# Kernel optimization log

Measured on AMD Instinct MI355X. Metric: run time of the kernel, lower is better.

## Reference

```python
import jax, jax.numpy as jnp
from jax import lax
import numpy as np

D_MODEL = 4096
BATCH = 1
SEQ = 8192
DEPTH = 2

N_BRANCH = 4
BRANCH_W = D_MODEL // 4
MLSTM_HEADS = 8
MLSTM_DH = BRANCH_W // MLSTM_HEADS
MLSTM_CHUNK = 128
GMLP_GROUPS = 8
GMLP_GW = BRANCH_W // GMLP_GROUPS
GMLP_CHUNK = 128
RGLRU_BLOCKS = 8
RGLRU_BW = BRANCH_W // RGLRU_BLOCKS
RGLRU_CONV = 4
RGLRU_C = 8.0
SCONV_K = 3
EPS = 1e-6

SPLIT_SIZES = (
    5 * BRANCH_W + 2 * MLSTM_HEADS,
    3 * BRANCH_W,
    2 * BRANCH_W,
    4 * BRANCH_W,
    N_BRANCH * D_MODEL,
)
SPLIT_POINTS = tuple(int(p) for p in np.cumsum(SPLIT_SIZES)[:-1])
PROJ_W = sum(SPLIT_SIZES)


def rms_norm(x, w):
    xf = x.astype(jnp.float32)
    y = xf * lax.rsqrt(jnp.mean(xf * xf, axis=-1, keepdims=True) + EPS)
    return (y * w.astype(jnp.float32)).astype(x.dtype)


def layer_norm(x, w, b):
    xf = x.astype(jnp.float32)
    mu = jnp.mean(xf, axis=-1, keepdims=True)
    xc = xf - mu
    var = jnp.mean(xc * xc, axis=-1, keepdims=True)
    return (xc * lax.rsqrt(var + EPS) * w.astype(jnp.float32) + b.astype(jnp.float32)).astype(x.dtype)


def causal_dwconv(x, w):
    K = w.shape[0]
    S = x.shape[1]
    xp = jnp.pad(x, ((0, 0), (K - 1, 0), (0, 0)))
    y = xp[:, 0:S] * w[0]
    for k in range(1, K):
        y = y + xp[:, k:k + S] * w[k]
    return y


def mlstm_chunkwise(q, k, v, i_pre, f_pre):
    B, S, NH, DH = q.shape
    L = MLSTM_CHUNK
    NC = S // L
    k = k * (DH ** -0.5)
    lf = jax.nn.log_sigmoid(f_pre)

    def to_chunks(t):
        return t.reshape(B, NC, L, NH, DH).transpose(1, 0, 3, 2, 4)

    def gate_chunks(t):
        return t.reshape(B, NC, L, NH).transpose(1, 0, 3, 2)

    tril = jnp.tril(jnp.ones((L, L), dtype=bool))

    def step(carry, xs):
        C, n, m = carry
        qc, kc, vc, ic, fc = xs
        b = jnp.cumsum(fc, axis=-1)
        inter = b + m[..., None]
        dmat = jnp.where(tril, b[..., :, None] - b[..., None, :] + ic[..., None, :], -jnp.inf)
        m_t = jnp.maximum(inter, jnp.max(dmat, axis=-1))
        w_intra = jnp.exp(dmat - m_t[..., None])
        w_inter = jnp.exp(inter - m_t)
        scores = jnp.einsum('bhtd,bhsd->bhts', qc, kc) * w_intra
        num = jnp.einsum('bhts,bhse->bhte', scores, vc) + w_inter[..., None] * jnp.einsum('bhed,bhtd->bhte', C, qc)
        den = jnp.sum(scores, axis=-1) + w_inter * jnp.einsum('bhd,bhtd->bht', n, qc)
        h = num / jnp.maximum(jnp.abs(den), jnp.exp(-m_t))[..., None]
        b_last = b[..., -1]
        w_src = b_last[..., None] - b + ic
        m_new = jnp.maximum(b_last + m, jnp.max(w_src, axis=-1))
        decay = jnp.exp(b_last + m - m_new)
        ws = jnp.exp(w_src - m_new[..., None])
        C_new = decay[..., None, None] * C + jnp.einsum('bhs,bhse,bhsd->bhed', ws, vc, kc)
        n_new = decay[..., None] * n + jnp.einsum('bhs,bhsd->bhd', ws, kc)
        return (C_new, n_new, m_new), h

    init = (jnp.zeros((B, NH, DH, DH), jnp.float32),
            jnp.zeros((B, NH, DH), jnp.float32),
            jnp.zeros((B, NH), jnp.float32))
    xs = (to_chunks(q), to_chunks(k), to_chunks(v), gate_chunks(i_pre), gate_chunks(lf))
    _, h = lax.scan(step, init, xs)
    return h.transpose(1, 0, 3, 2, 4).reshape(B, S, NH * DH)


def rglru_scan(x, r_pre, i_pre, a_param):
    xf = x.astype(jnp.float32)
    r = jax.nn.sigmoid(r_pre.astype(jnp.float32))
    ig = jax.nn.sigmoid(i_pre.astype(jnp.float32))
    log_a = -RGLRU_C * r * jax.nn.softplus(-a_param.astype(jnp.float32))
    a = jnp.exp(log_a)
    mult = jnp.sqrt(-jnp.expm1(2.0 * log_a))
    first = (jnp.arange(x.shape[1]) == 0)[None, :, None]
    mult = jnp.where(first, 1.0, mult)
    bx = mult * ig * xf

    def combine(lhs, rhs):
        a1, b1 = lhs
        a2, b2 = rhs
        return a1 * a2, a2 * b1 + b2

    _, h = lax.associative_scan(combine, (a, bx), axis=1)
    return h.astype(x.dtype)


def hybrid_layer(x, pre_w, post_w, w_in, mlstm_gate_bias, mlstm_norm_w, gmlp_ln_w, gmlp_ln_b,
                 gmlp_w_s, gmlp_b_s, rglru_conv_w, rglru_conv_b, rglru_w_gate, rglru_b_gate,
                 rglru_a_param, sconv_w, w_branch, w_out):
    B, S, _ = x.shape
    h = rms_norm(x, pre_w)
    proj = h @ w_in
    p_a, p_b, p_c, p_d, p_g = jnp.split(proj, SPLIT_POINTS, axis=-1)

    q, k, v, o, z_a = jnp.split(p_a[..., :5 * BRANCH_W], 5, axis=-1)
    gates = p_a[..., 5 * BRANCH_W:].astype(jnp.float32) + mlstm_gate_bias.astype(jnp.float32)
    i_pre, f_pre = gates[..., :MLSTM_HEADS], gates[..., MLSTM_HEADS:]
    heads = lambda t: t.astype(jnp.float32).reshape(B, S, MLSTM_HEADS, MLSTM_DH)
    y_a = mlstm_chunkwise(heads(q), heads(k), heads(v), i_pre, f_pre)
    y_a = rms_norm(y_a.reshape(B, S, MLSTM_HEADS, MLSTM_DH),
                   mlstm_norm_w.reshape(MLSTM_HEADS, MLSTM_DH)).reshape(B, S, BRANCH_W)
    y_a = (y_a * jax.nn.sigmoid(o.astype(jnp.float32))).astype(x.dtype) * jax.nn.silu(z_a)

    u, vg, z_b = jnp.split(p_b, 3, axis=-1)
    vg = layer_norm(vg, gmlp_ln_w, gmlp_ln_b).reshape(B, S // GMLP_CHUNK, GMLP_CHUNK, GMLP_GROUPS, GMLP_GW)
    w_causal = jnp.tril(gmlp_w_s)
    sp = jnp.einsum('gts,bnsgc->bntgc', w_causal, vg) + gmlp_b_s.T[None, None, :, :, None]
    y_b = u * sp.reshape(B, S, BRANCH_W) * jax.nn.silu(z_b)

    xc, z_c = jnp.split(p_c, 2, axis=-1)
    xc = causal_dwconv(xc, rglru_conv_w) + rglru_conv_b
    gt = jnp.einsum('bsnc,ncd->bsnd', xc.reshape(B, S, RGLRU_BLOCKS, RGLRU_BW), rglru_w_gate)
    r_pre = gt[..., :RGLRU_BW].reshape(B, S, BRANCH_W) + rglru_b_gate[:BRANCH_W]
    ri_pre = gt[..., RGLRU_BW:].reshape(B, S, BRANCH_W) + rglru_b_gate[BRANCH_W:]
    y_c = rglru_scan(xc, r_pre, ri_pre, rglru_a_param) * jax.nn.silu(z_c)

    bg, cg, xd, z_d = jnp.split(p_d, 4, axis=-1)
    y_d = bg * causal_dwconv(cg * xd, sconv_w) * jax.nn.silu(z_d)

    ys = jnp.stack([y_a, y_b, y_c, y_d], axis=2)
    branch = jnp.einsum('bsgc,gcd->bsgd', ys, w_branch)
    gate = jax.nn.sigmoid(p_g.reshape(B, S, N_BRANCH, D_MODEL))
    merged = jnp.einsum('bsgd,bsgd->bsd', gate, branch)
    out = merged @ w_out
    return x + rms_norm(out, post_w)


def setup_inputs(seed: int = 0) -> dict:
    key = jax.random.key(seed)
    ks = jax.random.split(key, 20)
    f32 = jnp.float32
    nrm = lambda k, shape, s: jax.random.normal(k, shape, f32) * s
    x = jax.random.normal(ks[0], (BATCH, SEQ, D_MODEL), f32)
    pre_w = 1.0 + nrm(ks[1], (DEPTH, D_MODEL), 0.1)
    post_w = 1.0 + nrm(ks[2], (DEPTH, D_MODEL), 0.1)
    w_in = nrm(ks[3], (DEPTH, D_MODEL, PROJ_W), D_MODEL ** -0.5)
    f_bias = jnp.linspace(3.0, 6.0, MLSTM_HEADS, dtype=f32)
    mlstm_gate_bias = jnp.concatenate([
        nrm(ks[4], (DEPTH, MLSTM_HEADS), 0.1),
        f_bias[None, :] + nrm(ks[5], (DEPTH, MLSTM_HEADS), 0.1)], axis=-1)
    mlstm_norm_w = 1.0 + nrm(ks[6], (DEPTH, BRANCH_W), 0.1)
    gmlp_ln_w = 1.0 + nrm(ks[7], (DEPTH, BRANCH_W), 0.1)
    gmlp_ln_b = nrm(ks[8], (DEPTH, BRANCH_W), 0.01)
    gmlp_w_s = nrm(ks[9], (DEPTH, GMLP_GROUPS, GMLP_CHUNK, GMLP_CHUNK), GMLP_CHUNK ** -0.5)
    gmlp_b_s = 1.0 + nrm(ks[10], (DEPTH, GMLP_GROUPS, GMLP_CHUNK), 0.1)
    rglru_conv_w = nrm(ks[11], (DEPTH, RGLRU_CONV, BRANCH_W), RGLRU_CONV ** -0.5)
    rglru_conv_b = nrm(ks[12], (DEPTH, BRANCH_W), 0.01)
    rglru_w_gate = nrm(ks[13], (DEPTH, RGLRU_BLOCKS, RGLRU_BW, 2 * RGLRU_BW), RGLRU_BW ** -0.5)
    rglru_b_gate = nrm(ks[14], (DEPTH, 2 * BRANCH_W), 0.01)
    u = jax.random.uniform(ks[15], (DEPTH, BRANCH_W), f32, 0.9, 0.999)
    s = u ** (1.0 / RGLRU_C)
    rglru_a_param = jnp.log(s) - jnp.log1p(-s)
    sconv_w = nrm(ks[16], (DEPTH, SCONV_K, BRANCH_W), SCONV_K ** -0.5)
    w_branch = nrm(ks[17], (DEPTH, N_BRANCH, BRANCH_W, D_MODEL), BRANCH_W ** -0.5)
    w_out = nrm(ks[18], (DEPTH, D_MODEL, D_MODEL), D_MODEL ** -0.5)
    return {'x': x, 'pre_w': pre_w, 'post_w': post_w, 'w_in': w_in,
            'mlstm_gate_bias': mlstm_gate_bias, 'mlstm_norm_w': mlstm_norm_w,
            'gmlp_ln_w': gmlp_ln_w, 'gmlp_ln_b': gmlp_ln_b, 'gmlp_w_s': gmlp_w_s, 'gmlp_b_s': gmlp_b_s,
            'rglru_conv_w': rglru_conv_w, 'rglru_conv_b': rglru_conv_b, 'rglru_w_gate': rglru_w_gate,
            'rglru_b_gate': rglru_b_gate, 'rglru_a_param': rglru_a_param, 'sconv_w': sconv_w,
            'w_branch': w_branch, 'w_out': w_out}


def reference(x, pre_w, post_w, w_in, mlstm_gate_bias, mlstm_norm_w, gmlp_ln_w, gmlp_ln_b,
              gmlp_w_s, gmlp_b_s, rglru_conv_w, rglru_conv_b, rglru_w_gate, rglru_b_gate,
              rglru_a_param, sconv_w, w_branch, w_out):
    for l in range(DEPTH):
        x = hybrid_layer(x, pre_w[l], post_w[l], w_in[l], mlstm_gate_bias[l], mlstm_norm_w[l],
                         gmlp_ln_w[l], gmlp_ln_b[l], gmlp_w_s[l], gmlp_b_s[l], rglru_conv_w[l],
                         rglru_conv_b[l], rglru_w_gate[l], rglru_b_gate[l], rglru_a_param[l],
                         sconv_w[l], w_branch[l], w_out[l])
    return x
```

## Files before the change

kernel.hip:

```cpp
#include <hip/hip_runtime.h>
#include <cstdio>
#include <cstdint>

#define LAS __attribute__((address_space(3)))
#define GAS __attribute__((address_space(1)))
typedef unsigned short bf16_t;
typedef short bf16x8 __attribute__((ext_vector_type(8)));
typedef short bf16x4 __attribute__((ext_vector_type(4)));
typedef float f32x4 __attribute__((ext_vector_type(4)));
typedef float f32x2 __attribute__((ext_vector_type(2)));
typedef unsigned u32x4 __attribute__((ext_vector_type(4)));
typedef unsigned u32x2 __attribute__((ext_vector_type(2)));
typedef LAS unsigned char lds_u8;

constexpr int DM = 4096, SEQ = 8192, DEPTH = 2, BW = 1024, NHEAD = 8, LCH = 128, NCH = 64;
constexpr int PROJ_W = 30736, NP = 30720;
constexpr int C_Q = 0, C_K = 1024, C_V = 2048, C_O = 3072, C_ZA = 4096, C_U = 5120, C_VG = 6144, C_ZB = 7168, C_XC = 8192, C_ZC = 9216,
              C_BG = 10240, C_CG = 11264, C_XD = 12288, C_ZD = 13312, C_G = 14336;
constexpr float EPS = 1e-6f;

constexpr size_t MiB = 1u << 20;
constexpr size_t WS_CTL = 0, CTL_ZERO_BYTES = 1 * MiB;
constexpr size_t WS_WIN = 16 * MiB;
constexpr size_t WIN_L = (size_t)NP * DM * 2;
constexpr size_t WS_WBR = 496 * MiB;
constexpr size_t WS_WOUT = 560 * MiB;
constexpr size_t WSQ_L = (size_t)DM * DM * 2;
constexpr size_t WS_WG = 624 * MiB;
constexpr size_t WS_GWT = 625 * MiB;
constexpr size_t WS_RWT = 626 * MiB;
constexpr size_t WS_H = 640 * MiB;
constexpr size_t WS_PROJ = 704 * MiB;
constexpr size_t WS_YS = 1184 * MiB;
constexpr size_t WS_MERGED = 1248 * MiB;
constexpr size_t WS_OUT = 1312 * MiB;
constexpr size_t WS_X1 = 1440 * MiB;
constexpr size_t WS_SS = 1568 * MiB;
// ... 101 lines not shown
namespace pg8 {
constexpr int BM = 256, BK = 64, HALF = 128, HTB = HALF * BK * 2, STAGE_BYTES = 8 * HTB, NXCD = 8, WGM = 8;
__host__ __device__ __forceinline__ int lds_byte(int r, int c) { const int st = (r >> 4) * 2 + (c >> 5), rr = r & 15, cc = c & 31, ob = rr * 64 + cc * 2; return st * 1024 + (ob ^ (((ob >> 9) & 1) << 5)); }
__host__ __device__ __forceinline__ void stage_rc(int b, int& R, int& C) { const int st = b / 1024, sb = b % 1024, swz = sb ^ (((sb >> 9) & 1) << 5); R = (st >> 1) * 16 + swz / 64; C = (st & 1) * 32 + (swz % 64) / 2; }
__host__ __device__ __forceinline__ int perm32(int rho) { const int n = rho >> 4, i = rho & 15; return 8 * (i >> 2) + 4 * n + (i & 3); }

struct Unit { int pm, pn, g; };
struct Gemm { const bf16_t* A; const bf16_t* Bt; int lda, ldb, K; };

struct StaticOrder {
    int nM, nN, nwg, G, c, gdiv;
    __device__ void init(int M, int N, int G_, int c_, int gdiv_) { nM = M / BM; nN = N / BM; nwg = nM * nN; G = G_; c = c_; gdiv = gdiv_; }
    __device__ bool next(int i, Unit& u) const {
        const int ti = i / gdiv; u.g = i - ti * gdiv;
        const long L = (long)ti * G + c; if (L >= nwg) return false;
        int wgid = (int)L; { const int q = nwg / NXCD, r = nwg % NXCD, xcd = wgid % NXCD, off = wgid / NXCD; wgid = (xcd < r ? xcd * (q + 1) : r * (q + 1) + (xcd - r) * q) + off; }
        const int nig = WGM * nN, gid = wgid / nig, fm = gid * WGM, gsz = (nM - fm) < WGM ? (nM - fm) : WGM;
        u.pm = fm + ((wgid % nig) % gsz); u.pn = (wgid % nig) / gsz; return true;
    }
};


struct EpiProj {
    static constexpr bool PERM = true;
    bf16_t* O;
    __device__ __forceinline__ void operator()(const f32x4 (&acc)[2][2][4][2], const Unit& u, int wr, int wc, int fr, int fq) const {
        const int row0 = u.pm * BM + wr * 64 + fr, col0 = u.pn * BM + wc * 32 + 8 * fq;
        const int seg = u.pn >> 2;
        const int mode = (seg == 3 || seg >= 14) ? 1 : ((seg == 4 || seg == 7 || seg == 9 || seg == 13) ? 2 : 0);
#pragma unroll
        for (int ai = 0; ai < 2; ++ai)
#pragma unroll
            for (int m = 0; m < 4; ++m) { bf16_t* rowp = O + (size_t)(row0 + ai * HALF + m * 16) * NP + col0;
#pragma unroll
                for (int bj = 0; bj < 2; ++bj) { f32x4 v0 = acc[ai][bj][m][0], v1 = acc[ai][bj][m][1];
                    if (mode != 0) {
#pragma unroll
                        for (int j = 0; j < 4; ++j) { const float s0 = sigmoidf_(v0[j]), s1 = sigmoidf_(v1[j]); v0[j] = (mode == 1) ? s0 : v0[j] * s0; v1[j] = (mode == 1) ? s1 : v1[j] * s1; }
                    }
                    u32x4 w; w.x = cvt_pk_bf16(v0[0], v0[1]); w.y = cvt_pk_bf16(v0[2], v0[3]); w.z = cvt_pk_bf16(v1[0], v1[1]); w.w = cvt_pk_bf16(v1[2], v1[3]);
                    *(u32x4*)(rowp + bj * HALF) = w; } }
    }
};
struct EpiMerge {
    static constexpr bool PERM = true;
    const bf16_t* G; float* M32; bf16_t* MERGED;
    __device__ __forceinline__ void operator()(const f32x4 (&acc)[2][2][4][2], const Unit& u, int wr, int wc, int fr, int fq) const {
        const int row0 = u.pm * BM + wr * 64 + fr, col0 = u.pn * BM + wc * 32 + 8 * fq;
        const int g = u.g;
#pragma unroll
        for (int ai = 0; ai < 2; ++ai)
#pragma unroll
            for (int m = 0; m < 4; ++m) { const size_t r = (size_t)(row0 + ai * HALF + m * 16);
#pragma unroll
                for (int bj = 0; bj < 2; ++bj) { const int c = col0 + bj * HALF;
                    const u32x4 gw = *(const u32x4*)(G + r * NP + (size_t)g * DM + c);
                    float gf[8]; unpack8(gw, gf);
                    f32x4 v0 = acc[ai][bj][m][0], v1 = acc[ai][bj][m][1];
                    v0[0] *= gf[0]; v0[1] *= gf[1]; v0[2] *= gf[2]; v0[3] *= gf[3]; v1[0] *= gf[4]; v1[1] *= gf[5]; v1[2] *= gf[6]; v1[3] *= gf[7];
                    float* mp = M32 + r * DM + c;
                    if (g > 0) { v0 += *(const f32x4*)mp; v1 += *(const f32x4*)(mp + 4); }
                    if (g < 3) { *(f32x4*)mp = v0; *(f32x4*)(mp + 4) = v1; }
                    else { u32x4 w; w.x = cvt_pk_bf16(v0[0], v0[1]); w.y = cvt_pk_bf16(v0[2], v0[3]); w.z = cvt_pk_bf16(v1[0], v1[1]); w.w = cvt_pk_bf16(v1[2], v1[3]);
                        *(u32x4*)(MERGED + r * DM + c) = w; } }
                asm volatile("" ::: "memory"); }
    }
};
struct EpiOut {
    static constexpr bool PERM = false;
    float* OUT; float* SS;
    __device__ __forceinline__ void operator()(const f32x4 (&acc)[2][2][4][2], const Unit& u, int wr, int wc, int fr, int fq) const {
        const int row0 = u.pm * BM + wr * 64 + fr, col0 = u.pn * BM + wc * 32 + 4 * fq;
#pragma unroll
        for (int ai = 0; ai < 2; ++ai)
#pragma unroll
            for (int m = 0; m < 4; ++m) { const size_t r = (size_t)(row0 + ai * HALF + m * 16); float* rowp = OUT + r * DM + col0; float q = 0.f;
#pragma unroll
                for (int bj = 0; bj < 2; ++bj)
#pragma unroll
                    for (int n = 0; n < 2; ++n) { const f32x4 v = acc[ai][bj][m][n]; *(f32x4*)(rowp + bj * HALF + n * 16) = v; q += (v[0] * v[0] + v[1] * v[1]) + (v[2] * v[2] + v[3] * v[3]); }
                q += __shfl_xor(q, 16); q += __shfl_xor(q, 32);
                if (fq == 0) SS[r * 64 + u.pn * 4 + wc] = q; }
    }
};

template <class Epi>
__device__ __forceinline__ void gemm_phase(lds_u8* lds, const Gemm g, const StaticOrder& S, const Epi& E) {
    int tid = threadIdx.x; asm volatile("" : "+v"(tid));
    const int wid = __builtin_amdgcn_readfirstlane(tid >> 6), lane = tid & 63, wr = wid >> 2, wc = wid & 3, fr = lane & 15, fq = lane >> 4;
    const int K = g.K, nt = K / BK;
    unsigned voffA[2], voffB[2];
#pragma unroll
    for (int i = 0; i < 2; ++i) { int R, C; stage_rc(tid * 16 + i * 8192, R, C); const int Rb = Epi::PERM ? ((R & ~31) + perm32(R & 31)) : R;
        voffA[i] = (unsigned)(R * g.lda + C) * 2u; voffB[i] = (unsigned)(Rb * g.ldb + C) * 2u; }
// ... 32 lines not shown
    PG8_WAIT_V(2); PG8_BAR;
    PG8_STAGE(PG8_SB(1, 0), cB + kstep, voffB); PG8_STAGE(PG8_SA(1, 0), cA + kstep, voffA); PG8_STAGE(PG8_SB(1, 1), cB + hstepB + kstep, voffB);
    PG8_WAIT_V(6); PG8_BAR;
    for (;;) {
        const bool has_next = S.next(ui + 1, nxt);
        const char* nA = has_next ? (const char*)g.A + (size_t)nxt.pm * tstepA + (size_t)nxt.g * K * 2 : cA; const char* nB = has_next ? (const char*)g.Bt + (size_t)nxt.pn * tstepB + (size_t)nxt.g * K * 2 : cB;
        for (int t = 0; t < nt; t += 2) {
            const bool last = (t == nt - 2);
            const char* a1 = cA + (size_t)(t + 1) * kstep;
            const char* a2 = last ? nA : cA + (size_t)(t + 2) * kstep; const char* b2 = last ? nB : cB + (size_t)(t + 2) * kstep;
            const char* a3 = a2 + kstep; const char* b3 = b2 + kstep;
            PG8_LDB(B0, 0, 0); PG8_LDB(B1, 0, 1); PG8_SCHED; PG8_LDA(At, 0, 0); PG8_STAGE(PG8_SA(1, 1), a1 + hstepA, voffA);
            PG8_WAIT_V(8); PG8_WAIT_L(0); PG8_BAR; PG8_MMA(0, 0, At, B0); PG8_MMA(0, 1, At, B1); PG8_BAR; PG8_SCHED;
            PG8_LDA(At, 0, 1); PG8_STAGE(PG8_SB(0, 0), b2, voffB); PG8_STAGE(PG8_SB(0, 1), b2 + hstepB, voffB); PG8_STAGE(PG8_SA(0, 0), a2, voffA);
            PG8_WAIT_V(8); PG8_WAIT_L(0); PG8_BAR; PG8_MMA(1, 0, At, B0); PG8_MMA(1, 1, At, B1); PG8_BAR; PG8_SCHED;
            PG8_LDB(B0, 1, 0); PG8_LDB(B1, 1, 1); PG8_SCHED; PG8_LDA(At, 1, 0); PG8_STAGE(PG8_SA(0, 1), a2 + hstepA, voffA);
            PG8_WAIT_V(8); PG8_WAIT_L(0); PG8_BAR; PG8_MMA(0, 0, At, B0); PG8_MMA(0, 1, At, B1); PG8_BAR; PG8_SCHED;
            PG8_LDA(At, 1, 1); PG8_STAGE(PG8_SB(1, 0), b3, voffB); PG8_STAGE(PG8_SB(1, 1), b3 + hstepB, voffB); PG8_STAGE(PG8_SA(1, 0), a3, voffA);
            PG8_WAIT_V(8); PG8_WAIT_L(0); PG8_BAR; PG8_MMA(1, 0, At, B0); PG8_MMA(1, 1, At, B1); PG8_BAR; PG8_SCHED;
        }
        if (wr == 0) PG8_BAR;
        E(acc, cur, wr, wc, fr, fq);
        if (!has_next) break;
#pragma unroll
        for (int a = 0; a < 2; ++a)
#pragma unroll
            for (int b = 0; b < 2; ++b)
#pragma unroll
                for (int m = 0; m < 4; ++m)
#pragma unroll
                    for (int n = 0; n < 2; ++n) acc[a][b][m][n] = (f32x4){0.f, 0.f, 0.f, 0.f};
        cur = nxt; cA = nA; cB = nB; ++ui;
        if (wr == 1) PG8_BAR;
    }
    PG8_WAIT_V(0);
    PG8_BAR;
#undef PG8_SA
#undef PG8_SB
#undef PG8_STAGE
#undef PG8_LDA
#undef PG8_LDB
#undef PG8_MMA
#undef PG8_WAIT_V
#undef PG8_WAIT_L
#undef PG8_BAR
#undef PG8_SCHED
}
}

struct Frame {
    lds_u8* lds;
    int G, bid;
    const float* in[18];
    float* out;
// ... 144 lines not shown
            u32x2* ho = (u32x2*)(H + (size_t)row * DM) + lane;
#pragma unroll
            for (int j = 0; j < 16; ++j) { v[j] = v[j] * rstd * pw[64 * j]; u32x2 w; w.x = pk2(v[j][0], v[j][1]); w.y = pk2(v[j][2], v[j][3]); ho[64 * j] = w; }
            float mine = 0.f;
#pragma unroll 4
            for (int g = 0; g < 16; ++g) { float a = 0.f;
#pragma unroll
                for (int j = 0; j < 16; ++j) { const u32x2 w = *(const LAS u32x2*)(F.lds + g * 8192 + (256 * j + 4 * lane) * 2);
                    a += v[j][0] * __uint_as_float(w.x << 16) + v[j][1] * __uint_as_float(w.x & 0xffff0000u) + v[j][2] * __uint_as_float(w.y << 16) + v[j][3] * __uint_as_float(w.y & 0xffff0000u); }
                a = wave_sum(a); mine = (lane == g) ? a : mine; }
            if (lane < 16) GATES[(size_t)row * 16 + lane] = mine + gbias[lane];
        }
    }
    __syncthreads();
}

__device__ __forceinline__ float log_sigmoidf_(float x) { return x >= 0.f ? -log1pf(expf(-x)) : x - log1pf(expf(x)); }

__device__ __forceinline__ void mlstm_c1(Frame& F, int unit) {
    PHASE_TID();
    const int h = unit >> 6, c = unit & 63, t0 = c * LCH;
    const bf16_t* PROJ = (const bf16_t*)(F.ws + WS_PROJ); const float* GATES = (const float*)(F.ws + WS_GATES);
    lds_u8* Vs = F.lds; lds_u8* Ks = F.lds + TILE_B;
    LAS float* sLF = (LAS float*)(F.lds + SCAL_OFF); LAS float* sI = sLF + 128; LAS float* sA = sLF + 256; LAS float* sWS = sLF + 384; LAS float* sX = sLF + 512;
    __syncthreads();
    if (tid < 128) { const float fp = GATES[(size_t)(t0 + tid) * 16 + 8 + h]; sLF[tid] = log_sigmoidf_(fp); sI[tid] = GATES[(size_t)(t0 + tid) * 16 + h]; }
    __syncthreads();
    if (tid == 0) {
        float* TB = (float*)(F.ws + WS_TB) + (size_t)h * SEQ + t0; float* TA = TB + (size_t)8 * SEQ; float* TU = TA + (size_t)8 * SEQ;
        float b = 0.f, u = -3.0e38f;
        for (int t = 0; t < 128; ++t) { b += sLF[t]; const float a = sI[t] - b; u = fmaxf(u, a); sA[t] = a; TB[t] = b; TA[t] = a; TU[t] = u; }
        sX[0] = u; sX[1] = b;
        float* BL = (float*)(F.ws + WS_DN + 256 * 1024); float* ML = BL + 1024;
        BL[h * 64 + c] = b; ML[h * 64 + c] = b + u;
    }
    __syncthreads();
    if (tid < 128) sWS[tid] = expf(sA[tid] - sX[0]);
    __syncthreads();
#pragma unroll
    for (int p = 0; p < 4; ++p) { const int row = p * 32 + (tid >> 4), cc = (tid & 15) * 8; const size_t gro = (size_t)(t0 + row) * NP + h * 128 + cc;
        *(LAS u32x4*)(Vs + row * TP + cc * 2) = *(const u32x4*)(PROJ + gro + C_V);
        float kf[8]; unpack8(*(const u32x4*)(PROJ + gro + C_K), kf); const float w = sWS[row];
#pragma unroll
        for (int j = 0; j < 8; ++j) kf[j] *= w;
        *(LAS u32x4*)(Ks + row * TP + cc * 2) = pack8(kf); }
    __syncthreads();
    f32x4 acc[2][4];
    mm128<true, true>(acc, Vs, Ks, wave, lane);
    float* DC = (float*)(F.ws + WS_DC) + (size_t)unit * 16384;
    { const int rb = (wave >> 1) * 32 + 4 * (lane >> 4), cb = (wave & 1) * 64 + (lane & 15);
#pragma unroll
      for (int mi = 0; mi < 2; ++mi)
#pragma unroll
        for (int ni = 0; ni < 4; ++ni)
#pragma unroll
            for (int r = 0; r < 4; ++r) DC[(rb + mi * 16 + r) * 128 + cb + ni * 16] = acc[mi][ni][r]; }
    if (tid < 128) { float s = 0.f; for (int t = 0; t < 128; ++t) s += bf2f(*(const LAS unsigned short*)(Ks + t * TP + tid * 2));
        ((float*)(F.ws + WS_DN))[(size_t)unit * 128 + tid] = s; }
}

__device__ __forceinline__ void mlstm_c2(Frame& F) {
    const float* DC = (const float*)(F.ws + WS_DC); const float* DN = (const float*)(F.ws + WS_DN);
    const float* BL = (const float*)(F.ws + WS_DN + 256 * 1024); const float* ML = BL + 1024;
    bf16_t* CST = (bf16_t*)(F.ws + WS_CST); float* NST = (float*)(F.ws + WS_NST); float* MST = (float*)(F.ws + WS_NST + 256 * 1024);
    PHASE_TID();
    const int gt = F.bid * 512 + tid, NGT = F.G * 512;
    for (int e = gt; e < 8 * 16384; e += NGT) {
        const int h = e >> 14, idx = e & 16383;
        float m = 0.f, C = 0.f, n = 0.f;
        for (int c = 0; c < NCH; ++c) {
            const size_t u = (size_t)h * 64 + c;
            CST[u * 16384 + idx] = (bf16_t)f2bf(C);
            if (idx < 128) NST[u * 128 + idx] = n;
            if (idx == 0) MST[u] = m;
            const float bl = BL[u], ml = ML[u];
            const float mn = fmaxf(bl + m, ml), dec = expf(bl + m - mn), sc = expf(ml - mn);
            C = dec * C + sc * DC[u * 16384 + idx];
            if (idx < 128) n = dec * n + sc * DN[u * 128 + idx];
            m = mn;
        }
    }
}

__device__ __forceinline__ void mlstm_c3(Frame& F, int unit, int l) {
    PHASE_TID();
    const int h = unit >> 6, c = unit & 63, t0 = c * LCH;
    const bf16_t* PROJ = (const bf16_t*)(F.ws + WS_PROJ);
    lds_u8* Qs = F.lds; lds_u8* Ks = F.lds + TILE_B; lds_u8* Vs = F.lds + 2 * TILE_B; lds_u8* Cs = F.lds + 3 * TILE_B;
    LAS float* sA = (LAS float*)(F.lds + SCAL_OFF); LAS float* sM = sA + 128; LAS float* sWi = sA + 256; LAS float* sEm = sA + 384; LAS float* sN = sA + 512;
    LAS float* sDen = sA + 640;   LAS float* sNq = sA + 896;
    __syncthreads();
    tile_g2l(Qs, PROJ + (size_t)t0 * NP + C_Q + h * 128, NP, tid);
    tile_g2l(Ks, PROJ + (size_t)t0 * NP + C_K + h * 128, NP, tid);
    tile_g2l(Vs, PROJ + (size_t)t0 * NP + C_V + h * 128, NP, tid);
    tile_g2l(Cs, (const bf16_t*)(F.ws + WS_CST) + (size_t)unit * 16384, 128, tid);
    if (tid < 128) {
        const float* TB = (const float*)(F.ws + WS_TB) + (size_t)h * SEQ + t0; const float* TA = TB + (size_t)8 * SEQ; const float* TU = TA + (size_t)8 * SEQ;
        const float mc = ((const float*)(F.ws + WS_NST + 256 * 1024))[unit];
        const float b = TB[tid], a = TA[tid], u = TU[tid], M = fmaxf(mc, u);
        sA[tid] = a; sM[tid] = M; sWi[tid] = expf(mc - M); sEm[tid] = expf(-(b + M));
        sN[tid] = ((const float*)(F.ws + WS_NST))[(size_t)unit * 128 + tid];
    }
// ... 95 lines not shown
    for (int p = 0; p < 4; ++p) { const int t = p * 32 + (tid >> 4), cc = (tid & 15) * 8; const size_t gro = (size_t)(t0 + t) * NP + g * 128 + cc;
        float uf[8], zf[8]; unpack8(*(const u32x4*)(PROJ + gro + C_U), uf); unpack8(*(const u32x4*)(PROJ + gro + C_ZB), zf); const float b = bs[t];
        float y[8];
#pragma unroll
        for (int j = 0; j < 8; ++j) y[j] = uf[j] * (st[t * SP + cc + j] + b) * zf[j];
        *(u32x4*)(YS + (size_t)(t0 + t) * DM + BW + g * 128 + cc) = pack8(y); }
}

__device__ __forceinline__ void rglru_conv8(const bf16_t* PROJ, int tg, int chg, const float* cw, const float* cb, float (&x)[8]) {
#pragma unroll
    for (int j = 0; j < 8; ++j) x[j] = cb[chg + j];
#pragma unroll
    for (int k = 0; k < 4; ++k) { const int ts = tg - 3 + k; if (ts >= 0) { float f[8]; unpack8(*(const u32x4*)(PROJ + (size_t)ts * NP + C_XC + chg), f);
#pragma unroll
        for (int j = 0; j < 8; ++j) x[j] += cw[k * BW + chg + j] * f[j]; } }
}
__device__ __forceinline__ void rglru_c1(Frame& F, int unit, int l) {
    PHASE_TID();
    const int c = unit >> 3, n = unit & 7, t0 = c * LCH;
    const bf16_t* PROJ = (const bf16_t*)(F.ws + WS_PROJ);
    const float* cw = F.in[10] + (size_t)l * 4 * BW; const float* cb = F.in[11] + (size_t)l * BW;
    lds_u8* Xs = F.lds; lds_u8* Wr = F.lds + TILE_B; lds_u8* Wi = F.lds + 2 * TILE_B;
    LAS float* stR = (LAS float*)F.lds; LAS float* stI = (LAS float*)(F.lds + 2 * TILE_B);
    __syncthreads();
#pragma unroll
    for (int p = 0; p < 4; ++p) { const int t = p * 32 + (tid >> 4), cc = (tid & 15) * 8; float x[8]; rglru_conv8(PROJ, t0 + t, n * 128 + cc, cw, cb, x);
        *(LAS u32x4*)(Xs + t * TP + cc * 2) = pack8(x); }
    const bf16_t* RWT = (const bf16_t*)(F.ws + WS_RWT) + ((size_t)l * 8 + n) * 256 * 128;
    tile_g2l(Wr, RWT, 128, tid); tile_g2l(Wi, RWT + 128 * 128, 128, tid);
    __syncthreads();
    f32x4 accR[2][4], accI[2][4];
    mm128<false, false>(accR, Xs, Wr, wave, lane);
    mm128<false, false>(accI, Xs, Wi, wave, lane);
    __syncthreads();
    acc_to_stage(accR, stR, wave, lane); acc_to_stage(accI, stI, wave, lane);
    __syncthreads();
    const float* bgate = F.in[13] + (size_t)l * 2 * BW; const float* ap = F.in[14] + (size_t)l * BW;
#pragma unroll
    for (int p = 0; p < 4; ++p) { const int t = p * 32 + (tid >> 4), cc = (tid & 15) * 8, chg = n * 128 + cc; float x[8]; rglru_conv8(PROJ, t0 + t, chg, cw, cb, x);
#pragma unroll
        for (int j = 0; j < 8; ++j) { const float r = sigmoidf_(stR[t * SP + cc + j] + bgate[chg + j]), ig = sigmoidf_(stI[t * SP + cc + j] + bgate[BW + chg + j]);
            const float av = ap[chg + j]; const float spl = (av > 0.f) ? log1pf(expf(-av)) : (-av + log1pf(expf(av)));
            const float la = -8.0f * r * spl; const float a = expf(la); float mult = sqrtf(fmaxf(-expm1f(2.0f * la), 0.f)); if (t0 + t == 0) mult = 1.0f;
            stR[t * SP + cc + j] = a; stI[t * SP + cc + j] = mult * ig * x[j]; } }
    __syncthreads();
    if (tid < 128) { float hh = 0.f, A = 1.f; float* HL = (float*)(F.ws + WS_HLOC) + (size_t)t0 * BW + n * 128 + tid; float* AC = (float*)(F.ws + WS_ACUM) + (size_t)t0 * BW + n * 128 + tid;
        for (int t = 0; t < 128; ++t) { const float a = stR[t * SP + tid], bx = stI[t * SP + tid]; hh = a * hh + bx; A *= a; HL[(size_t)t * BW] = hh; AC[(size_t)t * BW] = A; }
        float* AP = (float*)(F.ws + WS_APROD); AP[c * BW + n * 128 + tid] = A; AP[65536 + c * BW + n * 128 + tid] = hh; }
}
__device__ __forceinline__ void rglru_c3(Frame& F, int unit) {
    PHASE_TID();
    const int c = unit >> 3, n = unit & 7, t0 = c * LCH;
    const bf16_t* PROJ = (const bf16_t*)(F.ws + WS_PROJ);
    LAS float* sCarry = (LAS float*)(F.lds + SCAL_OFF);
    __syncthreads();
    if (tid < 128) { const float* AP = (const float*)(F.ws + WS_APROD) + n * 128 + tid; float carry = 0.f;
        for (int cp = 0; cp < c; ++cp) carry = AP[cp * BW] * carry + AP[65536 + cp * BW];
        sCarry[tid] = carry; }
    __syncthreads();
    const float* HL = (const float*)(F.ws + WS_HLOC); const float* AC = (const float*)(F.ws + WS_ACUM); bf16_t* YS = (bf16_t*)(F.ws + WS_YS);
#pragma unroll
    for (int p = 0; p < 4; ++p) { const int t = p * 32 + (tid >> 4), cc = (tid & 15) * 8; const size_t o = (size_t)(t0 + t) * BW + n * 128 + cc;
        const f32x4 h0 = *(const f32x4*)(HL + o), h1 = *(const f32x4*)(HL + o + 4), a0 = *(const f32x4*)(AC + o), a1 = *(const f32x4*)(AC + o + 4);
        float zf[8]; unpack8(*(const u32x4*)(PROJ + (size_t)(t0 + t) * NP + C_ZC + n * 128 + cc), zf);
        float y[8];
#pragma unroll
        for (int j = 0; j < 4; ++j) { y[j] = (h0[j] + a0[j] * sCarry[cc + j]) * zf[j]; y[4 + j] = (h1[j] + a1[j] * sCarry[cc + 4 + j]) * zf[4 + j]; }
        *(u32x4*)(YS + (size_t)(t0 + t) * DM + 2 * BW + n * 128 + cc) = pack8(y); }
}
__device__ __forceinline__ void sconv_unit(Frame& F, int unit, int l) {
    PHASE_TID();
// ... 9 lines not shown
#pragma unroll
            for (int j = 0; j < 8; ++j) acc[j] += sw[k * BW + chg + j] * (cg[j] * xd[j]); } }
        float bg[8], zf[8]; unpack8(*(const u32x4*)(PROJ + (size_t)t * NP + C_BG + chg), bg); unpack8(*(const u32x4*)(PROJ + (size_t)t * NP + C_ZD + chg), zf);
        float y[8];
#pragma unroll
        for (int j = 0; j < 8; ++j) y[j] = bg[j] * acc[j] * zf[j];
        *(u32x4*)(YS + (size_t)t * DM + 3 * BW + chg) = pack8(y); }
}

__global__ void __launch_bounds__(512, 2) hybrid_fwd(Args args) {
    extern __shared__ __attribute__((aligned(16))) unsigned char lds_raw[];
    Frame F;
    F.lds = (lds_u8*)lds_raw;
    F.G = gridDim.x; F.bid = blockIdx.x;
#pragma unroll
    for (int i = 0; i < 18; ++i) F.in[i] = args.in[i];
    F.out = args.out; F.ws = args.ws;
    volatile LAS unsigned* MISC = (volatile LAS unsigned*)(F.lds + MISC_OFF);
    if (threadIdx.x < 64) MISC[threadIdx.x] = 0u;
    __syncthreads();
    XcdBarrier bar = xcd_barrier_post((unsigned*)(F.ws + WS_CTL) + CW_BAR, MISC + 8);
#define GRID_BAR() xcd_barrier(bar)

    p0_prologue(F);
    GRID_BAR();
    for (int l = 0; l <= DEPTH; ++l) {
        norm_phase(F, l);
        if (l == DEPTH) break;
        GRID_BAR();
        {
            pg8::Gemm g{(const bf16_t*)(F.ws + WS_H), (const bf16_t*)(F.ws + WS_WIN + (size_t)l * WIN_L), DM, DM, DM};
            pg8::StaticOrder S; S.init(SEQ, NP, F.G, F.bid, 1);
            pg8::EpiProj E{(bf16_t*)(F.ws + WS_PROJ)};
            pg8::gemm_phase<pg8::EpiProj>(F.lds, g, S, E);
        }
        GRID_BAR();
        for (int u = F.bid; u < 512; u += F.G) mlstm_c1(F, u);
        for (int u = F.bid; u < 512; u += F.G) rglru_c1(F, u, l);
        for (int u = F.bid; u < 512; u += F.G) gmlp_unit(F, u, l);
        for (int u = F.bid; u < 512; u += F.G) sconv_unit(F, u, l);
        GRID_BAR();
        mlstm_c2(F);
        GRID_BAR();
        for (int u = F.bid; u < 512; u += F.G) mlstm_c3(F, u, l);
        for (int u = F.bid; u < 512; u += F.G) rglru_c3(F, u);
        GRID_BAR();
        {
            pg8::Gemm g{(const bf16_t*)(F.ws + WS_YS), (const bf16_t*)(F.ws + WS_WBR + (size_t)l * WSQ_L), DM, DM, BW};
            pg8::StaticOrder S; S.init(SEQ, DM, F.G, F.bid, 4);
            pg8::EpiMerge E{(const bf16_t*)(F.ws + WS_PROJ) + C_G, (float*)(F.ws + WS_OUT), (bf16_t*)(F.ws + WS_MERGED)};
            __syncthreads();
            pg8::gemm_phase<pg8::EpiMerge>(F.lds, g, S, E);
        }
        GRID_BAR();
        {
            pg8::Gemm g{(const bf16_t*)(F.ws + WS_MERGED), (const bf16_t*)(F.ws + WS_WOUT + (size_t)l * WSQ_L), DM, DM, DM};
            pg8::StaticOrder S; S.init(SEQ, DM, F.G, F.bid, 1);
            pg8::EpiOut E{(float*)(F.ws + WS_OUT), (float*)(F.ws + WS_SS)};
            pg8::gemm_phase<pg8::EpiOut>(F.lds, g, S, E);
        }
        GRID_BAR();
    }
}

extern "C" void kernel_launch(void* const* d_in, const int* in_sizes, int n_in, void* d_out, int out_size, void* d_ws, size_t ws_size, hipStream_t stream) {
    static int grid = 0;
    if (grid == 0) {
        if (n_in != 18 || in_sizes[0] != SEQ * DM || out_size != SEQ * DM || ws_size < WS_END) {
            fprintf(stderr, "kernel_launch: unexpected problem: n_in %d in0 %d out %d ws %zu (need %zu)\n", n_in, n_in > 0 ? in_sizes[0] : -1, out_size, ws_size, (size_t)WS_END); grid = -1; return; }
        int dev = 0, cus = 0, per_cu = 0;
        if (hipGetDevice(&dev) != hipSuccess || hipDeviceGetAttribute(&cus, hipDeviceAttributeMultiprocessorCount, dev) != hipSuccess) { fprintf(stderr, "kernel_launch: device query failed\n"); grid = -1; return; }
        if (hipFuncSetAttribute((const void*)hybrid_fwd, hipFuncAttributeMaxDynamicSharedMemorySize, LDS_BYTES) != hipSuccess) { fprintf(stderr, "kernel_launch: hipFuncSetAttribute failed\n"); grid = -1; return; }
        if (hipOccupancyMaxActiveBlocksPerMultiprocessor(&per_cu, (const void*)hybrid_fwd, 512, LDS_BYTES) != hipSuccess || per_cu < 1)
            fprintf(stderr, "kernel_launch: note: occupancy query reports %d workgroups per CU\n", per_cu);
        (void)hipGetLastError();
        grid = cus;
    }
    if (grid < 0) return;
    if (hipMemsetAsync((char*)d_ws + WS_CTL, 0, CTL_ZERO_BYTES, stream) != hipSuccess) { fprintf(stderr, "kernel_launch: memset failed\n"); return; }
    Args a{};
    for (int i = 0; i < 18; ++i) a.in[i] = (const float*)d_in[i];
    a.out = (float*)d_out; a.ws = (unsigned char*)d_ws;
    hipLaunchKernelGGL(hybrid_fwd, dim3(grid), dim3(512), LDS_BYTES, stream, a);
    const hipError_t le = hipPeekAtLastError();
// ... 3 lines not shown
```

Measured before the change: 5.876 ms.

## Chain merge GEMM in registers and parallelize mLSTM/RG-LRU scans

The merge GEMM epilogue no longer round-trips fp32 partial sums through global memory. It keeps the accumulator in registers across the four branch groups and rescales it by the ratio g[i]/g[i+1], clamping gates to 1e-12, which can hurt accuracy when gate values are tiny. The mLSTM chunk prologue replaces its serial single-thread scan with a wave-level shuffle scan and splits the column sums across all threads. The RG-LRU local scan is split into four segments with a carry combine, using a fast exp2 and a series expm1. mlstm_c2 prefetches eight chunks per step and uses fast exp; repeat macros for per-phase profiling are added with default 1.

```diff
diff --git a/kernel.hip b/kernel.hip
--- a/kernel.hip
+++ b/kernel.hip
@@ -13,6 +13,24 @@
 typedef unsigned u32x2 __attribute__((ext_vector_type(2)));
 typedef LAS unsigned char lds_u8;
 
+#ifndef REP_P0
+#define REP_P0 1
+#endif
+#ifndef REP_NORM
+#define REP_NORM 1
+#endif
+#ifndef REP_B
+#define REP_B 1
+#endif
+#ifndef REP_MIX
+#define REP_MIX 1
+#endif
+#ifndef REP_D
+#define REP_D 1
+#endif
+#ifndef REP_E
+#define REP_E 1
+#endif
 constexpr int DM = 4096, SEQ = 8192, DEPTH = 2, BW = 1024, NHEAD = 8, LCH = 128, NCH = 64;
 constexpr int PROJ_W = 30736, NP = 30720;
 constexpr int C_Q = 0, C_K = 1024, C_V = 2048, C_O = 3072, C_ZA = 4096, C_U = 5120, C_VG = 6144, C_ZB = 7168, C_XC = 8192, C_ZC = 9216,
@@ -160,9 +178,9 @@
 
 
 struct EpiProj {
-    static constexpr bool PERM = true;
+    static constexpr bool PERM = true, CHAIN = false;
     bf16_t* O;
-    __device__ __forceinline__ void operator()(const f32x4 (&acc)[2][2][4][2], const Unit& u, int wr, int wc, int fr, int fq) const {
+    __device__ __forceinline__ void operator()(f32x4 (&acc)[2][2][4][2], const Unit& u, int wr, int wc, int fr, int fq) const {
         const int row0 = u.pm * BM + wr * 64 + fr, col0 = u.pn * BM + wc * 32 + 8 * fq;
         const int seg = u.pn >> 2;
         const int mode = (seg == 3 || seg >= 14) ? 1 : ((seg == 4 || seg == 7 || seg == 9 || seg == 13) ? 2 : 0);
@@ -181,9 +199,9 @@
     }
 };
 struct EpiMerge {
-    static constexpr bool PERM = true;
-    const bf16_t* G; float* M32; bf16_t* MERGED;
-    __device__ __forceinline__ void operator()(const f32x4 (&acc)[2][2][4][2], const Unit& u, int wr, int wc, int fr, int fq) const {
+    static constexpr bool PERM = true, CHAIN = true;
+    const bf16_t* G; bf16_t* MERGED;
+    __device__ __forceinline__ void operator()(f32x4 (&acc)[2][2][4][2], const Unit& u, int wr, int wc, int fr, int fq) const {
         const int row0 = u.pm * BM + wr * 64 + fr, col0 = u.pn * BM + wc * 32 + 8 * fq;
         const int g = u.g;
 #pragma unroll
@@ -194,20 +212,23 @@
                 for (int bj = 0; bj < 2; ++bj) { const int c = col0 + bj * HALF;
                     const u32x4 gw = *(const u32x4*)(G + r * NP + (size_t)g * DM + c);
                     float gf[8]; unpack8(gw, gf);
+#pragma unroll
+                    for (int j = 0; j < 8; ++j) gf[j] = fmaxf(gf[j], 1e-12f);
+                    if (g < 3) { const u32x4 gn = *(const u32x4*)(G + r * NP + (size_t)(g + 1) * DM + c); float nf[8]; unpack8(gn, nf);
+#pragma unroll
+                        for (int j = 0; j < 8; ++j) gf[j] *= __builtin_amdgcn_rcpf(fmaxf(nf[j], 1e-12f)); }
                     f32x4 v0 = acc[ai][bj][m][0], v1 = acc[ai][bj][m][1];
                     v0[0] *= gf[0]; v0[1] *= gf[1]; v0[2] *= gf[2]; v0[3] *= gf[3]; v1[0] *= gf[4]; v1[1] *= gf[5]; v1[2] *= gf[6]; v1[3] *= gf[7];
-                    float* mp = M32 + r * DM + c;
-                    if (g > 0) { v0 += *(const f32x4*)mp; v1 += *(const f32x4*)(mp + 4); }
-                    if (g < 3) { *(f32x4*)mp = v0; *(f32x4*)(mp + 4) = v1; }
+                    if (g < 3) { acc[ai][bj][m][0] = v0; acc[ai][bj][m][1] = v1; }
                     else { u32x4 w; w.x = cvt_pk_bf16(v0[0], v0[1]); w.y = cvt_pk_bf16(v0[2], v0[3]); w.z = cvt_pk_bf16(v1[0], v1[1]); w.w = cvt_pk_bf16(v1[2], v1[3]);
                         *(u32x4*)(MERGED + r * DM + c) = w; } }
                 asm volatile("" ::: "memory"); }
     }
 };
 struct EpiOut {
-    static constexpr bool PERM = false;
+    static constexpr bool PERM = false, CHAIN = false;
     float* OUT; float* SS;
-    __device__ __forceinline__ void operator()(const f32x4 (&acc)[2][2][4][2], const Unit& u, int wr, int wc, int fr, int fq) const {
+    __device__ __forceinline__ void operator()(f32x4 (&acc)[2][2][4][2], const Unit& u, int wr, int wc, int fr, int fq) const {
         const int row0 = u.pm * BM + wr * 64 + fr, col0 = u.pn * BM + wc * 32 + 4 * fq;
 #pragma unroll
         for (int ai = 0; ai < 2; ++ai)
@@ -286,6 +307,7 @@
         if (wr == 0) PG8_BAR;
         E(acc, cur, wr, wc, fr, fq);
         if (!has_next) break;
+        if (!Epi::CHAIN || nxt.g == 0) {
 #pragma unroll
         for (int a = 0; a < 2; ++a)
 #pragma unroll
@@ -294,6 +316,7 @@
                 for (int m = 0; m < 4; ++m)
 #pragma unroll
                     for (int n = 0; n < 2; ++n) acc[a][b][m][n] = (f32x4){0.f, 0.f, 0.f, 0.f};
+        }
         cur = nxt; cA = nA; cB = nB; ++ui;
         if (wr == 1) PG8_BAR;
     }
@@ -484,25 +507,32 @@
     const int h = unit >> 6, c = unit & 63, t0 = c * LCH;
     const bf16_t* PROJ = (const bf16_t*)(F.ws + WS_PROJ); const float* GATES = (const float*)(F.ws + WS_GATES);
     lds_u8* Vs = F.lds; lds_u8* Ks = F.lds + TILE_B;
-    LAS float* sLF = (LAS float*)(F.lds + SCAL_OFF); LAS float* sI = sLF + 128; LAS float* sA = sLF + 256; LAS float* sWS = sLF + 384; LAS float* sX = sLF + 512;
-    __syncthreads();
-    if (tid < 128) { const float fp = GATES[(size_t)(t0 + tid) * 16 + 8 + h]; sLF[tid] = log_sigmoidf_(fp); sI[tid] = GATES[(size_t)(t0 + tid) * 16 + h]; }
-    __syncthreads();
-    if (tid == 0) {
+    LAS float* sA = (LAS float*)(F.lds + SCAL_OFF); LAS float* sX = sA + 128; LAS float* sP = sA + 256;
+    __syncthreads();
+    if (wave == 0) {
+        const int t = 2 * lane;
+        const float lf0 = log_sigmoidf_(GATES[(size_t)(t0 + t) * 16 + 8 + h]), lf1 = log_sigmoidf_(GATES[(size_t)(t0 + t + 1) * 16 + 8 + h]);
+        const float i0 = GATES[(size_t)(t0 + t) * 16 + h], i1 = GATES[(size_t)(t0 + t + 1) * 16 + h];
+        float sc = lf0 + lf1;
+#pragma unroll
+        for (int d = 1; d < 64; d <<= 1) { const float o = __shfl_up(sc, d); if (lane >= d) sc += o; }
+        const float b1 = sc, b0 = sc - lf1, a0 = i0 - b0, a1 = i1 - b1;
+        float mx = fmaxf(a0, a1);
+#pragma unroll
+        for (int d = 1; d < 64; d <<= 1) { const float o = __shfl_up(mx, d); if (lane >= d) mx = fmaxf(mx, o); }
+        float mprev = __shfl_up(mx, 1); if (lane == 0) mprev = -3.0e38f;
+        const float u0 = fmaxf(mprev, a0), u1 = mx;
         float* TB = (float*)(F.ws + WS_TB) + (size_t)h * SEQ + t0; float* TA = TB + (size_t)8 * SEQ; float* TU = TA + (size_t)8 * SEQ;
-        float b = 0.f, u = -3.0e38f;
-        for (int t = 0; t < 128; ++t) { b += sLF[t]; const float a = sI[t] - b; u = fmaxf(u, a); sA[t] = a; TB[t] = b; TA[t] = a; TU[t] = u; }
-        sX[0] = u; sX[1] = b;
-        float* BL = (float*)(F.ws + WS_DN + 256 * 1024); float* ML = BL + 1024;
-        BL[h * 64 + c] = b; ML[h * 64 + c] = b + u;
-    }
-    __syncthreads();
-    if (tid < 128) sWS[tid] = expf(sA[tid] - sX[0]);
-    __syncthreads();
+        *(f32x2*)(TB + t) = (f32x2){b0, b1}; *(f32x2*)(TA + t) = (f32x2){a0, a1}; *(f32x2*)(TU + t) = (f32x2){u0, u1};
+        sA[t] = a0; sA[t + 1] = a1;
+        if (lane == 63) { sX[0] = u1; float* BL = (float*)(F.ws + WS_DN + 256 * 1024); float* ML = BL + 1024; BL[h * 64 + c] = b1; ML[h * 64 + c] = b1 + u1; }
+    }
+    __syncthreads();
+    const float umax = sX[0];
 #pragma unroll
     for (int p = 0; p < 4; ++p) { const int row = p * 32 + (tid >> 4), cc = (tid & 15) * 8; const size_t gro = (size_t)(t0 + row) * NP + h * 128 + cc;
         *(LAS u32x4*)(Vs + row * TP + cc * 2) = *(const u32x4*)(PROJ + gro + C_V);
-        float kf[8]; unpack8(*(const u32x4*)(PROJ + gro + C_K), kf); const float w = sWS[row];
+        float kf[8]; unpack8(*(const u32x4*)(PROJ + gro + C_K), kf); const float w = __expf(sA[row] - umax);
 #pragma unroll
         for (int j = 0; j < 8; ++j) kf[j] *= w;
         *(LAS u32x4*)(Ks + row * TP + cc * 2) = pack8(kf); }
@@ -517,8 +547,12 @@
         for (int ni = 0; ni < 4; ++ni)
 #pragma unroll
             for (int r = 0; r < 4; ++r) DC[(rb + mi * 16 + r) * 128 + cb + ni * 16] = acc[mi][ni][r]; }
-    if (tid < 128) { float s = 0.f; for (int t = 0; t < 128; ++t) s += bf2f(*(const LAS unsigned short*)(Ks + t * TP + tid * 2));
-        ((float*)(F.ws + WS_DN))[(size_t)unit * 128 + tid] = s; }
+    { const int d = tid & 127, sg = tid >> 7; float sum = 0.f;
+#pragma unroll 8
+      for (int t = 0; t < 32; ++t) sum += bf2f(*(const LAS unsigned short*)(Ks + (sg * 32 + t) * TP + d * 2));
+      sP[sg * 128 + d] = sum; }
+    __syncthreads();
+    if (tid < 128) ((float*)(F.ws + WS_DN))[(size_t)unit * 128 + tid] = (sP[tid] + sP[128 + tid]) + (sP[256 + tid] + sP[384 + tid]);
 }
 
 __device__ __forceinline__ void mlstm_c2(Frame& F) {
@@ -530,16 +564,18 @@
     for (int e = gt; e < 8 * 16384; e += NGT) {
         const int h = e >> 14, idx = e & 16383;
         float m = 0.f, C = 0.f, n = 0.f;
-        for (int c = 0; c < NCH; ++c) {
-            const size_t u = (size_t)h * 64 + c;
-            CST[u * 16384 + idx] = (bf16_t)f2bf(C);
-            if (idx < 128) NST[u * 128 + idx] = n;
-            if (idx == 0) MST[u] = m;
-            const float bl = BL[u], ml = ML[u];
-            const float mn = fmaxf(bl + m, ml), dec = expf(bl + m - mn), sc = expf(ml - mn);
-            C = dec * C + sc * DC[u * 16384 + idx];
-            if (idx < 128) n = dec * n + sc * DN[u * 128 + idx];
-            m = mn;
+        for (int c0 = 0; c0 < NCH; c0 += 8) {
+            float dc[8], dn[8];
+#pragma unroll
+            for (int j = 0; j < 8; ++j) { const size_t u = (size_t)h * 64 + c0 + j; dc[j] = DC[u * 16384 + idx]; dn[j] = (idx < 128) ? DN[u * 128 + idx] : 0.f; }
+#pragma unroll
+            for (int j = 0; j < 8; ++j) { const size_t u = (size_t)h * 64 + c0 + j;
+                CST[u * 16384 + idx] = (bf16_t)f2bf(C);
+                if (idx < 128) NST[u * 128 + idx] = n;
+                if (idx == 0) MST[u] = m;
+                const float bl = BL[u], ml = ML[u];
+                const float mn = fmaxf(bl + m, ml), dec = __expf(bl + m - mn), sc = __expf(ml - mn);
+                C = dec * C + sc * dc[j]; n = dec * n + sc * dn[j]; m = mn; }
         }
     }
 }
@@ -681,10 +717,12 @@
     const float* cw = F.in[10] + (size_t)l * 4 * BW; const float* cb = F.in[11] + (size_t)l * BW;
     lds_u8* Xs = F.lds; lds_u8* Wr = F.lds + TILE_B; lds_u8* Wi = F.lds + 2 * TILE_B;
     LAS float* stR = (LAS float*)F.lds; LAS float* stI = (LAS float*)(F.lds + 2 * TILE_B);
-    __syncthreads();
-#pragma unroll
-    for (int p = 0; p < 4; ++p) { const int t = p * 32 + (tid >> 4), cc = (tid & 15) * 8; float x[8]; rglru_conv8(PROJ, t0 + t, n * 128 + cc, cw, cb, x);
-        *(LAS u32x4*)(Xs + t * TP + cc * 2) = pack8(x); }
+    LAS float* sSegA = (LAS float*)(F.lds + SCAL_OFF); LAS float* sSegH = sSegA + 512;
+    __syncthreads();
+    float xv[4][8];
+#pragma unroll
+    for (int p = 0; p < 4; ++p) { const int t = p * 32 + (tid >> 4), cc = (tid & 15) * 8; rglru_conv8(PROJ, t0 + t, n * 128 + cc, cw, cb, xv[p]);
+        *(LAS u32x4*)(Xs + t * TP + cc * 2) = pack8(xv[p]); }
     const bf16_t* RWT = (const bf16_t*)(F.ws + WS_RWT) + ((size_t)l * 8 + n) * 256 * 128;
     tile_g2l(Wr, RWT, 128, tid); tile_g2l(Wi, RWT + 128 * 128, 128, tid);
     __syncthreads();
@@ -694,18 +732,39 @@
     __syncthreads();
     acc_to_stage(accR, stR, wave, lane); acc_to_stage(accI, stI, wave, lane);
     __syncthreads();
-    const float* bgate = F.in[13] + (size_t)l * 2 * BW; const float* ap = F.in[14] + (size_t)l * BW;
-#pragma unroll
-    for (int p = 0; p < 4; ++p) { const int t = p * 32 + (tid >> 4), cc = (tid & 15) * 8, chg = n * 128 + cc; float x[8]; rglru_conv8(PROJ, t0 + t, chg, cw, cb, x);
-#pragma unroll
-        for (int j = 0; j < 8; ++j) { const float r = sigmoidf_(stR[t * SP + cc + j] + bgate[chg + j]), ig = sigmoidf_(stI[t * SP + cc + j] + bgate[BW + chg + j]);
-            const float av = ap[chg + j]; const float spl = (av > 0.f) ? log1pf(expf(-av)) : (-av + log1pf(expf(av)));
-            const float la = -8.0f * r * spl; const float a = expf(la); float mult = sqrtf(fmaxf(-expm1f(2.0f * la), 0.f)); if (t0 + t == 0) mult = 1.0f;
-            stR[t * SP + cc + j] = a; stI[t * SP + cc + j] = mult * ig * x[j]; } }
-    __syncthreads();
-    if (tid < 128) { float hh = 0.f, A = 1.f; float* HL = (float*)(F.ws + WS_HLOC) + (size_t)t0 * BW + n * 128 + tid; float* AC = (float*)(F.ws + WS_ACUM) + (size_t)t0 * BW + n * 128 + tid;
-        for (int t = 0; t < 128; ++t) { const float a = stR[t * SP + tid], bx = stI[t * SP + tid]; hh = a * hh + bx; A *= a; HL[(size_t)t * BW] = hh; AC[(size_t)t * BW] = A; }
-        float* AP = (float*)(F.ws + WS_APROD); AP[c * BW + n * 128 + tid] = A; AP[65536 + c * BW + n * 128 + tid] = hh; }
+    {
+        const int cc = (tid & 15) * 8, chg = n * 128 + cc;
+        const float* bgate = F.in[13] + (size_t)l * 2 * BW; const float* ap = F.in[14] + (size_t)l * BW;
+        float spl8[8], br[8], bi[8];
+#pragma unroll
+        for (int j = 0; j < 8; ++j) { const float av = ap[chg + j]; spl8[j] = -8.0f * ((av > 0.f) ? log1pf(expf(-av)) : (-av + log1pf(expf(av)))); br[j] = bgate[chg + j]; bi[j] = bgate[BW + chg + j]; }
+#pragma unroll
+        for (int p = 0; p < 4; ++p) { const int t = p * 32 + (tid >> 4);
+#pragma unroll
+            for (int j = 0; j < 8; ++j) { const float r = sigmoidf_(stR[t * SP + cc + j] + br[j]), ig = sigmoidf_(stI[t * SP + cc + j] + bi[j]);
+                const float la = r * spl8[j]; const float a = __builtin_amdgcn_exp2f(1.44269504f * la);
+                const float x2 = 2.0f * la;
+                const float ser = -x2 * (1.0f + x2 * (0.5f + x2 * (0.16666667f + x2 * (0.041666668f + x2 * (0.0083333338f + x2 * 0.0013888889f)))));
+                const float em = (x2 > -0.5f) ? ser : (1.0f - a * a);
+                float mult = sqrtf(fmaxf(em, 0.f)); if (t0 + t == 0) mult = 1.0f;
+                stR[t * SP + cc + j] = a; stI[t * SP + cc + j] = mult * ig * xv[p][j]; } }
+    }
+    __syncthreads();
+    {
+        const int ch = tid & 127, sg = tid >> 7, tb = sg * 32;
+        float hh = 0.f, A = 1.f;
+#pragma unroll 8
+        for (int t = 0; t < 32; ++t) { const float a = stR[(tb + t) * SP + ch], bx = stI[(tb + t) * SP + ch]; hh = a * hh + bx; A *= a; }
+        sSegA[sg * 128 + ch] = A; sSegH[sg * 128 + ch] = hh;
+        __syncthreads();
+        float hc = 0.f, Ac = 1.f;
+        for (int q = 0; q < sg; ++q) { const float a = sSegA[q * 128 + ch]; hc = a * hc + sSegH[q * 128 + ch]; Ac *= a; }
+        float* HL = (float*)(F.ws + WS_HLOC) + (size_t)(t0 + tb) * BW + n * 128 + ch; float* AC = (float*)(F.ws + WS_ACUM) + (size_t)(t0 + tb) * BW + n * 128 + ch;
+        hh = hc; A = Ac;
+#pragma unroll 8
+        for (int t = 0; t < 32; ++t) { const float a = stR[(tb + t) * SP + ch], bx = stI[(tb + t) * SP + ch]; hh = a * hh + bx; A *= a; HL[(size_t)t * BW] = hh; AC[(size_t)t * BW] = A; }
+        if (sg == 3) { float* AP = (float*)(F.ws + WS_APROD); AP[c * BW + n * 128 + ch] = A; AP[65536 + c * BW + n * 128 + ch] = hh; }
+    }
 }
 __device__ __forceinline__ void rglru_c3(Frame& F, int unit) {
     PHASE_TID();
@@ -761,19 +820,19 @@
     XcdBarrier bar = xcd_barrier_post((unsigned*)(F.ws + WS_CTL) + CW_BAR, MISC + 8);
 #define GRID_BAR() xcd_barrier(bar)
 
-    p0_prologue(F);
-    GRID_BAR();
+    for (int rep = 0; rep < REP_P0; ++rep) { p0_prologue(F); GRID_BAR(); }
     for (int l = 0; l <= DEPTH; ++l) {
-        norm_phase(F, l);
+        for (int rep = 0; rep < REP_NORM; ++rep) norm_phase(F, l);
         if (l == DEPTH) break;
         GRID_BAR();
-        {
+        for (int rep = 0; rep < REP_B; ++rep) {
             pg8::Gemm g{(const bf16_t*)(F.ws + WS_H), (const bf16_t*)(F.ws + WS_WIN + (size_t)l * WIN_L), DM, DM, DM};
             pg8::StaticOrder S; S.init(SEQ, NP, F.G, F.bid, 1);
             pg8::EpiProj E{(bf16_t*)(F.ws + WS_PROJ)};
             pg8::gemm_phase<pg8::EpiProj>(F.lds, g, S, E);
-        }
-        GRID_BAR();
+            GRID_BAR();
+        }
+        for (int rep = 0; rep < REP_MIX; ++rep) {
         for (int u = F.bid; u < 512; u += F.G) mlstm_c1(F, u);
         for (int u = F.bid; u < 512; u += F.G) rglru_c1(F, u, l);
         for (int u = F.bid; u < 512; u += F.G) gmlp_unit(F, u, l);
@@ -784,21 +843,22 @@
         for (int u = F.bid; u < 512; u += F.G) mlstm_c3(F, u, l);
         for (int u = F.bid; u < 512; u += F.G) rglru_c3(F, u);
         GRID_BAR();
-        {
+        }
+        for (int rep = 0; rep < REP_D; ++rep) {
             pg8::Gemm g{(const bf16_t*)(F.ws + WS_YS), (const bf16_t*)(F.ws + WS_WBR + (size_t)l * WSQ_L), DM, DM, BW};
             pg8::StaticOrder S; S.init(SEQ, DM, F.G, F.bid, 4);
-            pg8::EpiMerge E{(const bf16_t*)(F.ws + WS_PROJ) + C_G, (float*)(F.ws + WS_OUT), (bf16_t*)(F.ws + WS_MERGED)};
+            pg8::EpiMerge E{(const bf16_t*)(F.ws + WS_PROJ) + C_G, (bf16_t*)(F.ws + WS_MERGED)};
             __syncthreads();
             pg8::gemm_phase<pg8::EpiMerge>(F.lds, g, S, E);
-        }
-        GRID_BAR();
-        {
+            GRID_BAR();
+        }
+        for (int rep = 0; rep < REP_E; ++rep) {
             pg8::Gemm g{(const bf16_t*)(F.ws + WS_MERGED), (const bf16_t*)(F.ws + WS_WOUT + (size_t)l * WSQ_L), DM, DM, DM};
             pg8::StaticOrder S; S.init(SEQ, DM, F.G, F.bid, 1);
             pg8::EpiOut E{(float*)(F.ws + WS_OUT), (float*)(F.ws + WS_SS)};
             pg8::gemm_phase<pg8::EpiOut>(F.lds, g, S, E);
-        }
-        GRID_BAR();
+            GRID_BAR();
+        }
     }
 }
 
```

New measurement: 5.597 ms. 4.7% less time.
